# Performance work log

Hardware: AMD Instinct MI355X
Metric: run time of the kernel (lower is better)

The kernel has to match this reference:

```python
"""Hybrid decoder trunk: DEPTH layers, each a single adaLN-modulated mixer sub-layer with DeepNorm post-LayerNorm.

Each layer runs three causal token mixers in parallel on the same modulated, normalised input h:
  A) stick-breaking attention (8 heads x 64), strictly causal, no softmax, no positional encoding;
  B) HGRN2 gated linear recurrence with 128x128 state expansion (4 heads), chunkwise form, layer-wise forget-gate lower bound;
  C) short gated depthwise width-3 causal convolution (512 channels).
All branch inputs, per-branch SiLU gate paths and the three per-channel merge gates come from ONE combined input projection.
Each branch is projected to D_MODEL, the three are merged by sigmoid gates, then one output projection.
Residual: x <- LayerNorm(alpha * x + (1 + gate_c) * y), alpha = (2*DEPTH)^(1/4).

Inputs:  x (BATCH, SEQ, D_MODEL), c (BATCH, D_MODEL), per-layer parameters stacked on a leading DEPTH axis.
Output:  (BATCH, SEQ, D_MODEL).
"""
import jax
import jax.numpy as jnp
from jax import lax
import numpy as np

D_MODEL = 1024
BATCH = 8
SEQ = 2048
DEPTH = 2

SB_HEADS = 8
SB_HEAD_DIM = 64
SB_WIDTH = SB_HEADS * SB_HEAD_DIM
SB_BLOCK = 128
HG_HEADS = 4
HG_HEAD_DIM = 128
HG_WIDTH = HG_HEADS * HG_HEAD_DIM
HG_CHUNK = 64
CONV_WIDTH = 512
CONV_K = 3
N_BRANCH = 3
IN_COLS = 4 * SB_WIDTH + 4 * HG_WIDTH + 4 * CONV_WIDTH + N_BRANCH * D_MODEL
LN_EPS = 1e-5
RMS_EPS = 1e-6


def _standardize(x):
    """Parameter-free LayerNorm over the last axis, float32 statistics, returns float32."""
    xf = x.astype(jnp.float32)
    mu = jnp.mean(xf, axis=-1, keepdims=True)
    xc = xf - mu
    var = jnp.mean(xc * xc, axis=-1, keepdims=True)
    return xc * lax.rsqrt(var + LN_EPS)


def _stick_breaking(q, k, v):
    """q, k, v: (B, S, H, dh). Returns (B, S, H, dh) float32.
    A[t,s] = sigmoid(z_ts) * prod_{s<j<t} (1 - sigmoid(z_tj)), s < t, z = q.k / sqrt(dh)."""
    B, S, H, dh = q.shape
    scale = dh ** -0.5
    qf = q.astype(jnp.float32)
    kf = k.astype(jnp.float32)
    vf = v.astype(jnp.float32)
    outs = []
    for blk in range(S // SB_BLOCK):
        t0 = blk * SB_BLOCK
        t1 = t0 + SB_BLOCK
        z = jnp.einsum('bthd,bshd->bhts', qf[:, t0:t1], kf[:, :t1]) * scale
        mask = jnp.arange(t1)[None, :] < (t0 + jnp.arange(SB_BLOCK))[:, None]
        log_1m_beta = jnp.where(mask, -jax.nn.softplus(z), 0.0)
        log_surv = lax.cumsum(log_1m_beta, axis=3, reverse=True) - log_1m_beta
        a = jnp.where(mask, jnp.exp(jax.nn.log_sigmoid(z) + log_surv), 0.0)
        outs.append(jnp.einsum('bhts,bshd->bthd', a, vf[:, :t1]))
    return jnp.concatenate(outs, axis=1)


def _hgrn2(q, f_pre, i_in, lb):
    """q, f_pre: (B,S,H,dk); i_in: (B,S,H,dv); lb: (H,dk) lower bound.
    f = lb + (1-lb) sigmoid(f_pre); S_t = diag(f_t) S_{t-1} + (1-f_t) i_t^T; o_t = S_t^T q_t.
    Chunkwise: exact in-chunk decays, recurrent state carried across chunks. Returns (B,S,H,dv) float32."""
    B, S, H, dk = q.shape
    dv = i_in.shape[-1]
    n_chunks = S // HG_CHUNK
    f = lb + (1.0 - lb) * jax.nn.sigmoid(f_pre.astype(jnp.float32))
    k = 1.0 - f
    g = jnp.log(f)

    def to_chunks(a):
        return a.reshape(B, n_chunks, HG_CHUNK, H, a.shape[-1]).transpose(1, 0, 3, 2, 4)

    qc = to_chunks(q.astype(jnp.float32))
    kc = to_chunks(k)
    vc = to_chunks(i_in.astype(jnp.float32))
    bc = jnp.cumsum(to_chunks(g), axis=3)
    causal = jnp.tril(jnp.ones((HG_CHUNK, HG_CHUNK), dtype=bool))

    def step(state, inp):
        q_c, k_c, v_c, b_c = inp
        inter = jnp.einsum('bhtd,bhde->bhte', q_c * jnp.exp(b_c), state)
        diff = b_c[:, :, :, None, :] - b_c[:, :, None, :, :]
        decay = jnp.exp(jnp.where(causal[:, :, None], diff, -jnp.inf))
        scores = jnp.einsum('bhtsd,bhsd->bhts', q_c[:, :, :, None, :] * decay, k_c)
        intra = jnp.einsum('bhts,bhse->bhte', scores, v_c)
        b_end = b_c[:, :, -1, :]
        k_dec = k_c * jnp.exp(b_end[:, :, None, :] - b_c)
        new_state = jnp.exp(b_end)[..., None] * state + jnp.einsum('bhsd,bhse->bhde', k_dec, v_c)
        return new_state, inter + intra

    state0 = jnp.zeros((B, H, dk, dv), jnp.float32)
    _, o = lax.scan(step, state0, (qc, kc, vc, bc))
    return o.transpose(1, 0, 3, 2, 4).reshape(B, S, H, dv)


def _short_conv(u, w):
    """Causal depthwise conv over positions. u: (B,S,C), w: (K,C). y_t = sum_k w[k] u_{t-K+1+k}."""
    ch = u.shape[-1]
    return lax.conv_general_dilated(
        u, w[:, None, :].astype(u.dtype), window_strides=(1,), padding=[(CONV_K - 1, 0)],
        dimension_numbers=('NWC', 'WIO', 'NWC'), feature_group_count=ch)


def setup_inputs(seed: int = 0) -> dict:
    key = jax.random.key(seed)
    ks = jax.random.split(key, 12)
    beta = (8.0 * DEPTH) ** -0.25

    def nrm(k, shape, scale):
        return jax.random.normal(k, shape, jnp.float32) * scale

    return {
        "x": nrm(ks[0], (BATCH, SEQ, D_MODEL), 1.0),
        "c": nrm(ks[1], (BATCH, D_MODEL), 1.0),
        "w_mod": nrm(ks[2], (DEPTH, D_MODEL, 3 * D_MODEL), 0.2 * D_MODEL ** -0.5),
        "b_mod": nrm(ks[3], (DEPTH, 3 * D_MODEL), 0.01),
        "w_in": nrm(ks[4], (DEPTH, D_MODEL, IN_COLS), D_MODEL ** -0.5),
        "conv_w": nrm(ks[5], (DEPTH, CONV_K, CONV_WIDTH), CONV_K ** -0.5),
        "hgrn_norm_w": 1.0 + nrm(ks[6], (DEPTH, HG_HEAD_DIM), 0.02),
        "lower_bounds": nrm(ks[7], (DEPTH, HG_WIDTH), 0.1),
        "w_branch": nrm(ks[8], (DEPTH, N_BRANCH, SB_WIDTH, D_MODEL), beta * SB_WIDTH ** -0.5),
        "w_out": nrm(ks[9], (DEPTH, D_MODEL, D_MODEL), beta * D_MODEL ** -0.5),
        "ln_g": 1.0 + nrm(ks[10], (DEPTH, D_MODEL), 0.02),
        "ln_b": nrm(ks[11], (DEPTH, D_MODEL), 0.02),
    }


def reference(x, c, w_mod, b_mod, w_in, conv_w, hgrn_norm_w, lower_bounds, w_branch, w_out, ln_g, ln_b):
    B, S, D = x.shape
    dt = x.dtype
    alpha = (2.0 * DEPTH) ** 0.25
    p = jax.nn.softmax(lower_bounds.astype(jnp.float32), axis=0)
    lbs = jnp.cumsum(p, axis=0) - p[0:1]
    sizes = [SB_WIDTH] * 4 + [HG_WIDTH] * 4 + [CONV_WIDTH] * 4 + [D_MODEL] * N_BRANCH
    splits = np.cumsum(sizes[:-1]).tolist()

    for l in range(DEPTH):
        mod = (c @ w_mod[l] + b_mod[l])[:, None, :]
        shift, scale, gate = jnp.split(mod.astype(jnp.float32), 3, axis=-1)
        h = (_standardize(x) * (1.0 + scale) + shift).astype(dt)

        proj = h @ w_in[l]
        (q_a, k_a, v_a, z_a, q_b, f_b, i_b, z_b,
         pre_c, post_c, u_c, z_c, g_a, g_b, g_c) = jnp.split(proj, splits, axis=-1)

        o_a = _stick_breaking(q_a.reshape(B, S, SB_HEADS, SB_HEAD_DIM),
                              k_a.reshape(B, S, SB_HEADS, SB_HEAD_DIM),
                              v_a.reshape(B, S, SB_HEADS, SB_HEAD_DIM)).reshape(B, S, SB_WIDTH)
        y_a = (o_a * jax.nn.silu(z_a.astype(jnp.float32))).astype(dt)

        o_b = _hgrn2(jax.nn.silu(q_b).reshape(B, S, HG_HEADS, HG_HEAD_DIM),
                     f_b.reshape(B, S, HG_HEADS, HG_HEAD_DIM),
                     i_b.reshape(B, S, HG_HEADS, HG_HEAD_DIM),
                     lbs[l].reshape(HG_HEADS, HG_HEAD_DIM))
        o_b = o_b * lax.rsqrt(jnp.mean(o_b * o_b, axis=-1, keepdims=True) + RMS_EPS)
        o_b = (o_b * hgrn_norm_w[l].astype(jnp.float32)).reshape(B, S, HG_WIDTH)
        y_b = (o_b * jax.nn.silu(z_b.astype(jnp.float32))).astype(dt)

        y_c = post_c * _short_conv(pre_c * u_c, conv_w[l]) * jax.nn.silu(z_c)

        merged = (jax.nn.sigmoid(g_a) * (y_a @ w_branch[l, 0])
                  + jax.nn.sigmoid(g_b) * (y_b @ w_branch[l, 1])
                  + jax.nn.sigmoid(g_c) * (y_c.astype(dt) @ w_branch[l, 2]))
        y = (merged @ w_out[l]).astype(jnp.float32)

        r = alpha * x.astype(jnp.float32) + (1.0 + gate) * y
        x = (_standardize(r) * ln_g[l] + ln_b[l]).astype(dt)
    return x
```

## Files before the change

kernel.hip:

```cpp
#include <hip/hip_runtime.h>
#include <hip/hip_cooperative_groups.h>
#include <cstdio>
#include <cstdint>
namespace cg = cooperative_groups;

#define LAS __attribute__((address_space(3)))
typedef unsigned short bf16_t;
typedef short bf16x8 __attribute__((ext_vector_type(8)));
typedef short s16x4 __attribute__((ext_vector_type(4)));
typedef float f32x2 __attribute__((ext_vector_type(2)));
typedef float f32x4 __attribute__((ext_vector_type(4)));
typedef float f32x16 __attribute__((ext_vector_type(16)));
typedef unsigned u32x2 __attribute__((ext_vector_type(2)));
typedef unsigned u32x4 __attribute__((ext_vector_type(4)));

constexpr int D_MODEL = 1024, BATCH = 8, SEQ = 2048, DEPTH = 2, M_TOK = BATCH * SEQ;
constexpr int IN_COLS = 9216, MIX_COLS = 6144;
constexpr int PITCH = 7168;
constexpr size_t PITCHB = (size_t)PITCH * 2;
constexpr int C_QA = 0, C_KA = 512, C_VA = 1024, C_ZA = 1536, C_QB = 2048, C_FB = 2560, C_IB = 3072, C_ZB = 3584, C_PRE = 4096, C_POST = 4608, C_U = 5120, C_ZC = 5632, C_H = 6144;
constexpr int C_MERGED = 4096;
constexpr float LN_EPS = 1e-5f, RMS_EPS = 1e-6f;
constexpr float LOG2E = 1.4426950408889634f;
constexpr float QSCALE = 0.125f * LOG2E;
constexpr float ALPHA = 1.4142135623730951f;

constexpr size_t WS_CTL = 0, CTL_BYTES = 65536;
constexpr size_t WS_MOD = 65536;
constexpr size_t WS_DEND = 256u << 10;
constexpr size_t WS_WIN = 1u << 20;
constexpr size_t WIN_L = (size_t)IN_COLS * 1024 * 2;
constexpr size_t WS_WB = WS_WIN + WIN_L;
constexpr size_t WB_L = (size_t)3 * 1024 * 1024 * 2;
constexpr size_t WS_WO = WS_WB + WB_L;
constexpr size_t WO_L = (size_t)1024 * 1024 * 2;
constexpr size_t WS_ACT = WS_WO + WO_L;
constexpr size_t WS_U = WS_ACT + (size_t)M_TOK * PITCHB;
constexpr size_t WS_X = WS_U + (size_t)32 * 32 * 128 * 128 * 2;
constexpr size_t WS_MODP = WS_X + 3 * 524288;
constexpr size_t WS_END = WS_MODP + (size_t)4 * DEPTH * BATCH * 3072 * 4;
constexpr size_t CTL_PANEL = 16384;

constexpr int LDS_BYTES = 147456;
constexpr int NTHREADS = 512;

struct Params {
    const float* x; const float* c; const float* w_mod; const float* b_mod; const float* w_in; const float* conv_w; const float* hgrn_norm_w;
    const float* lower_bounds; const float* w_branch; const float* w_out; const float* ln_g; const float* ln_b; float* out; unsigned char* ws;
};

typedef __bf16 bf16x2_t __attribute__((ext_vector_type(2)));
__device__ __forceinline__ unsigned cvt_pk_bf16(float lo, float hi) { const f32x2 v = {lo, hi}; const bf16x2_t b = __builtin_convertvector(v, bf16x2_t); return __builtin_bit_cast(unsigned, b); }
__device__ __forceinline__ float bf_lo(unsigned w) { return __uint_as_float(w << 16); }
__device__ __forceinline__ float bf_hi(unsigned w) { return __uint_as_float(w & 0xffff0000u); }
__device__ __forceinline__ float bf2f(bf16_t v) { return __uint_as_float((unsigned)v << 16); }
__device__ __forceinline__ float ex2(float v) { return __builtin_amdgcn_exp2f(v); }
__device__ __forceinline__ float lg2(float v) { return __builtin_amdgcn_logf(v); }
__device__ __forceinline__ float sigmoidf_(float v) { return __builtin_amdgcn_rcpf(1.0f + ex2(-v * LOG2E)); }
__device__ __forceinline__ float siluf_(float v) { return v * sigmoidf_(v); }
__device__ __forceinline__ float wave_sum(float v) {
#pragma unroll
    for (int o = 1; o < 64; o <<= 1) v += __shfl_xor(v, o);
    return v;
}
__device__ __forceinline__ int fresh_tid() { int t = threadIdx.x; asm volatile("" : "+v"(t)); return t; }
__device__ __forceinline__ int crow(int r, int hi) { return (r & 3) + 8 * (r >> 2) + 4 * hi; }

namespace pg8 {
constexpr int BM = 256, BK = 64, HALF = 128, HTB = HALF * BK * 2, STAGE_BYTES = 8 * HTB;
__device__ __forceinline__ int lds_byte(int r, int c) { const int st = (r >> 4) * 2 + (c >> 5), rr = r & 15, cc = c & 31, ob = rr * 64 + cc * 2; return st * 1024 + (ob ^ (((ob >> 9) & 1) << 5)); }
__device__ __forceinline__ void stage_rc(int b, int& R, int& C) { const int st = b / 1024, sb = b % 1024, swz = sb ^ (((sb >> 9) & 1) << 5); R = (st >> 1) * 16 + swz / 64; C = (st & 1) * 32 + (swz % 64) / 2; }
__device__ __forceinline__ int perm32(int rho) { const int n = rho >> 4, i = rho & 15; return 8 * (i >> 2) + 4 * n + (i & 3); }

// ... 70 lines not shown
#pragma unroll
                    for (int n = 0; n < 2; ++n) acc[a][b][m][n] = (f32x4){0.f, 0.f, 0.f, 0.f};
        cur = nxt; cA = nA; cB = nB; ++ui;
        if (wr == 1) PG8_BAR;
    }
    PG8_WAIT_V(0);
    PG8_BAR;
    if constexpr (Epi::AFTER_DRAIN) E.fused(acc, cur, wr, wc, fr, fq, lds, wid, lane);
#undef PG8_SA
#undef PG8_SB
#undef PG8_STAGE
#undef PG8_LDA
#undef PG8_LDB
#undef PG8_MMA
#undef PG8_WAIT_V
#undef PG8_WAIT_L
#undef PG8_BAR
#undef PG8_SCHED
}
}

struct SchedP1 {
    const char* A; const char* B; int G, vcu;
    __device__ __forceinline__ bool next(int i, pg8::Unit& u) const {
        const int U = i * G + vcu; if (U >= 64 * 24) return false;
        u.pm = 8 * ((U >> 5) & 7) + (U & 7); u.pn = 4 * (U >> 8) + ((U & 31) >> 3); u.j = 0; u.nt = 16;
        u.a = A + (size_t)u.pm * 256 * PITCHB; u.b = B + (size_t)u.pn * 256 * 2048; return true;
    }
};
struct SchedP3 {
    const char* ACTb; const char* Wg; const char* Wb; int G, vcu;
    __device__ __forceinline__ bool next(int i, pg8::Unit& u) const {
        const int T = vcu + (i / 6) * G; if (T >= 256) return false;
        const int s = i % 6; u.pm = 8 * (T >> 5) + (T & 7); u.pn = (T & 31) >> 3; u.j = s;
        const int j = s >> 1;
        if ((s & 1) == 0) { u.nt = 16; u.a = ACTb + (size_t)u.pm * 256 * PITCHB + C_H * 2; u.b = Wg + (size_t)(1024 * j + 256 * u.pn) * 2048; }
        else { u.nt = 8; u.a = ACTb + (size_t)u.pm * 256 * PITCHB + (size_t)(C_ZA + 2048 * j) * 2; u.b = Wb + (size_t)(1024 * j + 256 * u.pn) * 2048; }
        return true;
    }
};
struct SchedP4 {
    const char* ACTb; const char* Wo; int G, vcu;
    __device__ __forceinline__ bool next(int i, pg8::Unit& u) const {
        const int T = vcu + i * G; if (T >= 256) return false;
        u.pm = 8 * (T >> 5) + (T & 7); u.pn = (T & 31) >> 3; u.j = 0; u.nt = 16;
        u.a = ACTb + (size_t)u.pm * 256 * PITCHB + C_MERGED * 2; u.b = Wo + (size_t)(256 * u.pn) * 2048; return true;
    }
};

struct EpiP1 {
    static constexpr bool PERM = true, AFTER_DRAIN = false;
    bf16_t* ACT;
    __device__ __forceinline__ void operator()(const f32x4 (&acc)[2][2][4][2], const pg8::Unit& u, int wr, int wc, int fr, int fq) const {
        const int grp = u.pn >> 1;
        const int kind = (grp == 0) ? 1 : ((grp == 3 || grp == 4 || grp == 7 || grp == 11) ? 2 : 0);
        const int row0 = u.pm * 256 + wr * 64 + fr, col0 = u.pn * 256 + wc * 32 + 8 * fq;
#pragma unroll
        for (int ai = 0; ai < 2; ++ai)
#pragma unroll
            for (int m = 0; m < 4; ++m) { bf16_t* rowp = ACT + (size_t)(row0 + ai * 128 + m * 16) * PITCH + col0;
#pragma unroll
                for (int bj = 0; bj < 2; ++bj) { f32x4 v0 = acc[ai][bj][m][0], v1 = acc[ai][bj][m][1];
                    if (kind == 1) { v0 = v0 * QSCALE; v1 = v1 * QSCALE; }
                    else if (kind == 2) {
#pragma unroll
                        for (int e = 0; e < 4; ++e) { v0[e] = siluf_(v0[e]); v1[e] = siluf_(v1[e]); } }
                    u32x4 w; w.x = cvt_pk_bf16(v0[0], v0[1]); w.y = cvt_pk_bf16(v0[2], v0[3]); w.z = cvt_pk_bf16(v1[0], v1[1]); w.w = cvt_pk_bf16(v1[2], v1[3]);
                    *(u32x4*)(rowp + bj * 128) = w; } }
    }
};
struct EpiP3 {
    static constexpr bool PERM = true, AFTER_DRAIN = false;
    unsigned char* ACTb;
    __device__ __forceinline__ void operator()(const f32x4 (&acc)[2][2][4][2], const pg8::Unit& u, int wr, int wc, int fr, int fq) const {
        const int s = u.j, j = s >> 1;
        const int row0 = u.pm * 256 + wr * 64 + fr, cl0 = wc * 32 + 8 * fq;
        const unsigned toff = 512u * (unsigned)u.pn, soff = 5120u + 512u * (unsigned)u.pn, moff = (unsigned)(C_MERGED + 256 * u.pn) * 2u;
        if ((s & 1) == 0) {
#pragma unroll
            for (int ai = 0; ai < 2; ++ai)
#pragma unroll
                for (int m = 0; m < 4; ++m) { unsigned char* rowp = ACTb + (size_t)(row0 + ai * 128 + m * 16) * PITCHB;
#pragma unroll
                    for (int bj = 0; bj < 2; ++bj) { const f32x4 v0 = acc[ai][bj][m][0], v1 = acc[ai][bj][m][1];
                        u32x4 w; w.x = cvt_pk_bf16(v0[0], v0[1]); w.y = cvt_pk_bf16(v0[2], v0[3]); w.z = cvt_pk_bf16(v1[0], v1[1]); w.w = cvt_pk_bf16(v1[2], v1[3]);
                        *(u32x4*)(rowp + soff + (cl0 + bj * 128) * 2) = w; } }
        } else {
#pragma unroll
            for (int ai = 0; ai < 2; ++ai) {
                u32x4 gq[4][2], tq[4][2];
#pragma unroll
                for (int m = 0; m < 4; ++m) { unsigned char* rowp = ACTb + (size_t)(row0 + ai * 128 + m * 16) * PITCHB;
#pragma unroll
                    for (int bj = 0; bj < 2; ++bj) { gq[m][bj] = *(const u32x4*)(rowp + soff + (cl0 + bj * 128) * 2); if (j > 0) tq[m][bj] = *(const u32x4*)(rowp + toff + (cl0 + bj * 128) * 2); } }
#pragma unroll
                for (int m = 0; m < 4; ++m) { unsigned char* rowp = ACTb + (size_t)(row0 + ai * 128 + m * 16) * PITCHB;
#pragma unroll
                    for (int bj = 0; bj < 2; ++bj) { const f32x4 v0 = acc[ai][bj][m][0], v1 = acc[ai][bj][m][1]; const u32x4 g = gq[m][bj];
                        f32x4 t0 = (f32x4){sigmoidf_(bf_lo(g.x)) * v0[0], sigmoidf_(bf_hi(g.x)) * v0[1], sigmoidf_(bf_lo(g.y)) * v0[2], sigmoidf_(bf_hi(g.y)) * v0[3]};
                        f32x4 t1 = (f32x4){sigmoidf_(bf_lo(g.z)) * v1[0], sigmoidf_(bf_hi(g.z)) * v1[1], sigmoidf_(bf_lo(g.w)) * v1[2], sigmoidf_(bf_hi(g.w)) * v1[3]};
                        if (j > 0) { const u32x4 tv = tq[m][bj];
                            t0 = t0 + (f32x4){bf_lo(tv.x), bf_hi(tv.x), bf_lo(tv.y), bf_hi(tv.y)}; t1 = t1 + (f32x4){bf_lo(tv.z), bf_hi(tv.z), bf_lo(tv.w), bf_hi(tv.w)}; }
                        u32x4 w; w.x = cvt_pk_bf16(t0[0], t0[1]); w.y = cvt_pk_bf16(t0[2], t0[3]); w.z = cvt_pk_bf16(t1[0], t1[1]); w.w = cvt_pk_bf16(t1[2], t1[3]);
                        if (j < 2) *(u32x4*)(rowp + toff + (cl0 + bj * 128) * 2) = w; else *(u32x4*)(rowp + moff + (cl0 + bj * 128) * 2) = w;
                    } }
            }
        }
    }
};
// ... 67 lines not shown
#pragma unroll
                for (int n = 0; n < 2; ++n) gv[bj][n] = *(const f32x4*)(gp + col0 + bj * 128 + n * 16) + 1.0f;
#pragma unroll
            for (int ai = 0; ai < 2; ++ai)
#pragma unroll
                for (int m = 0; m < 4; ++m) { const size_t off = (size_t)(row0 + ai * 128 + m * 16) * D_MODEL + col0;
#pragma unroll
                    for (int bj = 0; bj < 2; ++bj)
#pragma unroll
                        for (int n = 0; n < 2; ++n) { const f32x4 xv = *(const f32x4*)(xprev + off + bj * 128 + n * 16); acc[ai][bj][m][n] = xv * ALPHA + gv[bj][n] * acc[ai][bj][m][n]; }
                    asm volatile("" : "+v"(acc[ai][0][m][0]), "+v"(acc[ai][0][m][1]), "+v"(acc[ai][1][m][0]), "+v"(acc[ai][1][m][1]));
                    if (m & 1) asm volatile("" ::: "memory"); }
        }
        st1.run(acc, u, wr, wc, fr, fq, lds, wid, lane);
        {
            f32x4 lg[2][2], lb[2][2];
#pragma unroll
            for (int bj = 0; bj < 2; ++bj)
#pragma unroll
                for (int n = 0; n < 2; ++n) { lg[bj][n] = *(const f32x4*)(lng + col0 + bj * 128 + n * 16); lb[bj][n] = *(const f32x4*)(lnb + col0 + bj * 128 + n * 16); }
#pragma unroll
            for (int ai = 0; ai < 2; ++ai)
#pragma unroll
                for (int m = 0; m < 4; ++m) { const int r = ai * 128 + wr * 64 + m * 16 + fr; const f32x2 sr = St[r]; const size_t off = (size_t)(u.pm * 256 + r) * D_MODEL + col0;
#pragma unroll
                    for (int bj = 0; bj < 2; ++bj)
#pragma unroll
                        for (int n = 0; n < 2; ++n) { const f32x4 x1 = (acc[ai][bj][m][n] - sr.x) * sr.y * lg[bj][n] + lb[bj][n]; acc[ai][bj][m][n] = x1; *(f32x4*)(out + off + bj * 128 + n * 16) = x1; }
                    asm volatile("" : "+v"(acc[ai][0][m][0]), "+v"(acc[ai][0][m][1]), "+v"(acc[ai][1][m][0]), "+v"(acc[ai][1][m][1]));
                    asm volatile("" ::: "memory"); }
        }
        if (modn) {
            st2.run(acc, u, wr, wc, fr, fq, lds, wid, lane);
            const float* mp = modn + (size_t)bidx * 3072;
            f32x4 sc[2][2], sh[2][2];
#pragma unroll
            for (int bj = 0; bj < 2; ++bj)
#pragma unroll
                for (int n = 0; n < 2; ++n) { sh[bj][n] = *(const f32x4*)(mp + col0 + bj * 128 + n * 16); sc[bj][n] = *(const f32x4*)(mp + 1024 + col0 + bj * 128 + n * 16) + 1.0f; }
#pragma unroll
            for (int ai = 0; ai < 2; ++ai)
#pragma unroll
                for (int m = 0; m < 4; ++m) { const int r = ai * 128 + wr * 64 + m * 16 + fr; const f32x2 sr = St[r]; bf16_t* hp = ACT + (size_t)(u.pm * 256 + r) * PITCH + C_H + col0;
#pragma unroll
                    for (int bj = 0; bj < 2; ++bj)
#pragma unroll
                        for (int n = 0; n < 2; ++n) { const f32x4 hv = (acc[ai][bj][m][n] - sr.x) * sr.y * sc[bj][n] + sh[bj][n];
                            u32x2 w; w.x = cvt_pk_bf16(hv[0], hv[1]); w.y = cvt_pk_bf16(hv[2], hv[3]); *(u32x2*)(hp + bj * 128 + n * 16) = w; }
                    asm volatile("" ::: "memory"); }
        }
    }
};

__device__ __forceinline__ void transpose_item(const float* W, int N, bf16_t* WT, int ldw, LAS float* scr, int item, int lane) {
    const int nblk = N / 32, kb = item / nblk, nb = item % nblk, k0 = 64 * kb, n0 = 32 * nb;
    const int kr = lane >> 3, n4 = (lane & 7) * 4;
    f32x4 v[8];
#pragma unroll
    for (int i = 0; i < 8; ++i) v[i] = *(const f32x4*)(W + (size_t)(k0 + 8 * i + kr) * N + n0 + n4);
#pragma unroll
    for (int i = 0; i < 8; ++i) { LAS float* d = scr + (8 * i + kr) * 33 + n4; d[0] = v[i].x; d[1] = v[i].y; d[2] = v[i].z; d[3] = v[i].w; }
    asm volatile("s_waitcnt lgkmcnt(0)" ::: "memory");
    const int c = lane & 7;
#pragma unroll
    for (int j = 0; j < 4; ++j) { const int n = (lane >> 3) + 8 * j; const LAS float* s = scr + (8 * c) * 33 + n;
        u32x4 o; o.x = cvt_pk_bf16(s[0 * 33], s[1 * 33]); o.y = cvt_pk_bf16(s[2 * 33], s[3 * 33]); o.z = cvt_pk_bf16(s[4 * 33], s[5 * 33]); o.w = cvt_pk_bf16(s[6 * 33], s[7 * 33]);
        *(u32x4*)(WT + (size_t)(n0 + n) * ldw + k0 + 8 * c) = o; }
    asm volatile("s_waitcnt lgkmcnt(0)" ::: "memory");
}

__device__ __forceinline__ void row_standardize(f32x4 (&v)[4]) {
    float s = 0.f;
#pragma unroll
    for (int j = 0; j < 4; ++j) s += (v[j].x + v[j].y) + (v[j].z + v[j].w);
    const float mean = wave_sum(s) * (1.f / D_MODEL); float s2 = 0.f;
#pragma unroll
    for (int j = 0; j < 4; ++j) { v[j] = v[j] - mean; s2 += (v[j].x * v[j].x + v[j].y * v[j].y) + (v[j].z * v[j].z + v[j].w * v[j].w); }
    const float rstd = __builtin_amdgcn_rsqf(wave_sum(s2) * (1.f / D_MODEL) + LN_EPS);
#pragma unroll
    for (int j = 0; j < 4; ++j) v[j] = v[j] * rstd;
}
__device__ __forceinline__ void write_h_row(const f32x4 (&v)[4], const float* modb, bf16_t* hrow, int lane) {
#pragma unroll
    for (int j = 0; j < 4; ++j) { const int col = 4 * (lane + 64 * j);
        const f32x4 sh = *(const f32x4*)(modb + col), sc = *(const f32x4*)(modb + 1024 + col);
        const f32x4 h = v[j] * (sc + 1.0f) + sh;
        u32x2 w; w.x = cvt_pk_bf16(h.x, h.y); w.y = cvt_pk_bf16(h.z, h.w);
        *(u32x2*)(hrow + col) = w; }
}

typedef short v4i16_t __attribute__((ext_vector_type(4)));
__device__ __forceinline__ s16x4 vtr(const LAS bf16_t* p) { return __builtin_bit_cast(s16x4, __builtin_amdgcn_ds_read_tr16_b64_v4i16((LAS v4i16_t*)p)); }
constexpr float STICK_DEAD = -44.0f;
__device__ __forceinline__ void attn_unit(LAS unsigned char* lds, bf16_t* ACT, int b, int h, int qb) {
    const int tid = fresh_tid(), lane = tid & 63, r32 = lane & 31, hi = lane >> 5;
    const int wid = __builtin_amdgcn_readfirstlane(tid >> 6);
    bf16_t* base = ACT + (size_t)b * SEQ * PITCH;
    const int tq0 = qb * 256 + wid * 32, tq = tq0 + r32;
    LAS bf16_t* Kw = (LAS bf16_t*)(lds + wid * 9728);
    LAS bf16_t* Vw = Kw + 32 * 72;
    LAS float* stg = (LAS float*)(lds + wid * 9728);
    bf16x8 qr[4];
#pragma unroll
    for (int d0 = 0; d0 < 4; ++d0) qr[d0] = *(const bf16x8*)(base + (size_t)tq * PITCH + C_QA + h * 64 + d0 * 16 + hi * 8);
    f32x16 o0, o1;
#pragma unroll
    for (int r = 0; r < 16; ++r) { o0[r] = 0.f; o1[r] = 0.f; }
    float R = 0.f;
    const int srow = lane >> 3, sch = lane & 7;
    const bf16_t* kg = base + (size_t)srow * PITCH + C_KA + h * 64 + sch * 8;
    const bf16_t* vg = base + (size_t)srow * PITCH + C_VA + h * 64 + sch * 8;
    const LAS bf16_t* vb = Vw + (4 * hi + ((lane & 15) >> 2)) * 80 + 16 * ((lane >> 4) & 1) + 4 * (lane & 3);
    u32x4 kreg[4], vreg[4];
    int kb = tq0;
#pragma unroll
    for (int i = 0; i < 4; ++i) { kreg[i] = *(const u32x4*)(kg + (size_t)(kb + 8 * i) * PITCH); vreg[i] = *(const u32x4*)(vg + (size_t)(kb + 8 * i) * PITCH); }
    for (;;) {
#pragma unroll
        for (int i = 0; i < 4; ++i) { *(LAS u32x4*)(Kw + (srow + 8 * i) * 72 + sch * 8) = kreg[i]; *(LAS u32x4*)(Vw + (srow + 8 * i) * 80 + sch * 8) = vreg[i]; }
        const int kbn = kb - 32;
// ... 168 lines not shown
#pragma unroll
                for (int ks = 0; ks < 8; ++ks) {
                    const bf16x8 a = *(const LAS bf16x8*)(Q1 + (32 * tb + r32) * 136 + 16 * ks + 8 * hi);
                    const bf16x8 bb = *(const LAS bf16x8*)(ST + (32 * eb + r32) * 136 + 16 * ks + 8 * hi);
                    o = __builtin_amdgcn_mfma_f32_32x32x16_bf16(a, bb, o, 0, 0, 0);
                }
            }
            if (wid < 4) {
                const int stb = wid & 1, ssb = wid >> 1;
                f32x16 sc;
#pragma unroll
                for (int r = 0; r < 16; ++r) sc[r] = 0.f;
                if (!(stb == 0 && ssb == 1)) {
#pragma unroll
                    for (int ks = 0; ks < 8; ++ks) {
                        const bf16x8 a = *(const LAS bf16x8*)(Q2 + (32 * stb + r32) * 136 + 16 * ks + 8 * hi);
                        const bf16x8 bb = *(const LAS bf16x8*)(K2 + (32 * ssb + r32) * 136 + 16 * ks + 8 * hi);
                        sc = __builtin_amdgcn_mfma_f32_32x32x16_bf16(a, bb, sc, 0, 0, 0);
                    }
                }
#pragma unroll
                for (int r = 0; r < 16; ++r) { const int t = 32 * stb + crow(r, hi), s = 32 * ssb + r32;
                    const float v = (s <= t) ? sc[r] : 0.f;
                    Pm[t * 72 + s] = (bf16_t)(cvt_pk_bf16(v, 0.f) & 0xffffu); }
            }
            __syncthreads();
            unsigned zz[8];
#pragma unroll
            for (int i = 0; i < 8; ++i) zz[i] = *(const unsigned*)(base + (size_t)(c * 64 + 8 * wid + i) * PITCH + C_ZB + 2 * lane);
#pragma unroll
            for (int ks = 0; ks < 4; ++ks) {
                const bf16x8 a = *(const LAS bf16x8*)(Pm + (32 * tb + r32) * 72 + 16 * ks + 8 * hi);
                const bf16x8 bb = *(const LAS bf16x8*)(VT + (32 * eb + r32) * 72 + 16 * ks + 8 * hi);
                o = __builtin_amdgcn_mfma_f32_32x32x16_bf16(a, bb, o, 0, 0, 0);
            }
#pragma unroll
            for (int r = 0; r < 16; ++r) OT[(32 * tb + crow(r, hi)) * 132 + 32 * eb + r32] = o[r];
            __syncthreads();
            {
                const f32x2 nwv = *(const f32x2*)(nw + 2 * lane);
#pragma unroll
                for (int i = 0; i < 8; ++i) { const int t = 8 * wid + i;
                    const f32x2 v = *(const LAS f32x2*)(OT + t * 132 + 2 * lane);
                    const float ss = wave_sum(v.x * v.x + v.y * v.y);
                    const float rstd = __builtin_amdgcn_rsqf(ss * (1.0f / 128.0f) + RMS_EPS);
                    unsigned* zp = (unsigned*)(base + (size_t)(c * 64 + t) * PITCH + C_ZB + 2 * lane);
                    *zp = cvt_pk_bf16(v.x * rstd * nwv.x * bf_lo(zz[i]), v.y * rstd * nwv.y * bf_hi(zz[i])); }
            }
        }
    }
    __syncthreads();
}

__device__ __forceinline__ void conv_item(bf16_t* ACT, const float* cw, int item) {
    const int tid = fresh_tid(), cgp = tid & 63, sub = tid >> 6;
    const int m0 = item * 64 + sub * 8, ch = cgp * 8;
    float w0[8], w1[8], w2[8];
#pragma unroll
    for (int e = 0; e < 8; ++e) { w0[e] = cw[ch + e]; w1[e] = cw[512 + ch + e]; w2[e] = cw[1024 + ch + e]; }
    float p1[8], p2[8];
#pragma unroll
    for (int e = 0; e < 8; ++e) { p1[e] = 0.f; p2[e] = 0.f; }
    if ((m0 % SEQ) != 0) {
        const bf16_t* r2 = ACT + (size_t)(m0 - 2) * PITCH + ch; const bf16_t* r1 = ACT + (size_t)(m0 - 1) * PITCH + ch;
        const u32x4 a2 = *(const u32x4*)(r2 + C_PRE), u2 = *(const u32x4*)(r2 + C_U), a1 = *(const u32x4*)(r1 + C_PRE), u1 = *(const u32x4*)(r1 + C_U);
        p2[0] = bf_lo(a2.x) * bf_lo(u2.x); p2[1] = bf_hi(a2.x) * bf_hi(u2.x); p2[2] = bf_lo(a2.y) * bf_lo(u2.y); p2[3] = bf_hi(a2.y) * bf_hi(u2.y);
        p2[4] = bf_lo(a2.z) * bf_lo(u2.z); p2[5] = bf_hi(a2.z) * bf_hi(u2.z); p2[6] = bf_lo(a2.w) * bf_lo(u2.w); p2[7] = bf_hi(a2.w) * bf_hi(u2.w);
        p1[0] = bf_lo(a1.x) * bf_lo(u1.x); p1[1] = bf_hi(a1.x) * bf_hi(u1.x); p1[2] = bf_lo(a1.y) * bf_lo(u1.y); p1[3] = bf_hi(a1.y) * bf_hi(u1.y);
        p1[4] = bf_lo(a1.z) * bf_lo(u1.z); p1[5] = bf_hi(a1.z) * bf_hi(u1.z); p1[6] = bf_lo(a1.w) * bf_lo(u1.w); p1[7] = bf_hi(a1.w) * bf_hi(u1.w);
    }
#pragma unroll
    for (int i = 0; i < 8; ++i) {
        bf16_t* rp = ACT + (size_t)(m0 + i) * PITCH + ch;
        const u32x4 a = *(const u32x4*)(rp + C_PRE), uu = *(const u32x4*)(rp + C_U), po = *(const u32x4*)(rp + C_POST), zz = *(const u32x4*)(rp + C_ZC);
        float pu[8], pv[8], zv[8];
        pu[0] = bf_lo(a.x) * bf_lo(uu.x); pu[1] = bf_hi(a.x) * bf_hi(uu.x); pu[2] = bf_lo(a.y) * bf_lo(uu.y); pu[3] = bf_hi(a.y) * bf_hi(uu.y);
        pu[4] = bf_lo(a.z) * bf_lo(uu.z); pu[5] = bf_hi(a.z) * bf_hi(uu.z); pu[6] = bf_lo(a.w) * bf_lo(uu.w); pu[7] = bf_hi(a.w) * bf_hi(uu.w);
        pv[0] = bf_lo(po.x); pv[1] = bf_hi(po.x); pv[2] = bf_lo(po.y); pv[3] = bf_hi(po.y); pv[4] = bf_lo(po.z); pv[5] = bf_hi(po.z); pv[6] = bf_lo(po.w); pv[7] = bf_hi(po.w);
        zv[0] = bf_lo(zz.x); zv[1] = bf_hi(zz.x); zv[2] = bf_lo(zz.y); zv[3] = bf_hi(zz.y); zv[4] = bf_lo(zz.z); zv[5] = bf_hi(zz.z); zv[6] = bf_lo(zz.w); zv[7] = bf_hi(zz.w);
        float y[8];
#pragma unroll
        for (int e = 0; e < 8; ++e) { y[e] = pv[e] * (w0[e] * p2[e] + w1[e] * p1[e] + w2[e] * pu[e]) * zv[e]; p2[e] = p1[e]; p1[e] = pu[e]; }
        u32x4 w; w.x = cvt_pk_bf16(y[0], y[1]); w.y = cvt_pk_bf16(y[2], y[3]); w.z = cvt_pk_bf16(y[4], y[5]); w.w = cvt_pk_bf16(y[6], y[7]);
        *(u32x4*)(rp + C_ZC) = w;
    }
}

__device__ __forceinline__ void convert_weights(const Params& P, int l, LAS unsigned char* lds, int gw, int NGW, int wid, int lane) {
    LAS float* scr = (LAS float*)(lds + wid * 16384);
    unsigned char* ws = P.ws;
    constexpr int I_IN = 16 * (IN_COLS / 32), I_B = 8 * 32, I_O = 16 * 32, I_L = I_IN + 3 * I_B + I_O;
    for (int it = gw; it < I_L; it += NGW) {
        int r = it;
        if (r < I_IN) { transpose_item(P.w_in + (size_t)l * 1024 * IN_COLS, IN_COLS, (bf16_t*)(ws + WS_WIN), 1024, scr, r, lane); continue; } r -= I_IN;
        if (r < 3 * I_B) { const int j = r / I_B; transpose_item(P.w_branch + (size_t)(l * 3 + j) * 512 * 1024, 1024, (bf16_t*)(ws + WS_WB) + (size_t)j * 1024 * 1024, 1024, scr, r % I_B, lane); continue; } r -= 3 * I_B;
        transpose_item(P.w_out + (size_t)l * 1024 * 1024, 1024, (bf16_t*)(ws + WS_WO), 1024, scr, r, lane);
    }
}

typedef const __attribute__((address_space(4))) Params* KParamsPtr;
#define XB_TMO      128
#define XB_XCNT(j)  (256  + 64 * (j))
#define XB_XSUB(j)  (1280 + 64 * (j))
#define XB_XGEN(j)  (2304 + 64 * (j))
#define XB_TOP      3328
#define XB_TOPGEN   3392
#define XCD_BAR_WORDS 3456
#define XB_SPIN_CAP (1u << 22)
__device__ __forceinline__ unsigned xb_ld(unsigned* p)              { return __hip_atomic_load(p, __ATOMIC_RELAXED, __HIP_MEMORY_SCOPE_AGENT); }
__device__ __forceinline__ unsigned xb_add(unsigned* p, unsigned v) { return __hip_atomic_fetch_add(p, v, __ATOMIC_RELAXED, __HIP_MEMORY_SCOPE_AGENT); }
__device__ __forceinline__ unsigned xb_xcc_id() { return (unsigned)__builtin_amdgcn_s_getreg((3 << 11) | 20) & 0xFu; }
#define XB_SPIN(cond, bar) do { unsigned _sp = 0; while (cond) { __builtin_amdgcn_s_sleep(1); \
    if ((++_sp & 255u) == 0u) { if (xb_ld(&(bar)[XB_TMO])) break; if (_sp > XB_SPIN_CAP) { atomicAdd(&(bar)[XB_TMO], 1u); break; } } } } while (0)
__device__ __forceinline__ void xcd_barrier_complete(unsigned* bar, unsigned x, unsigned& nloc, unsigned& nx) {
    const unsigned G = gridDim.x * gridDim.y * gridDim.z;
    unsigned sum, cnt, mine, sp = 0u;
    for (;;) {
        sum = 0u; cnt = 0u; mine = 0u;
#pragma unroll
        for (unsigned j = 0; j < 16; ++j) { const unsigned c = xb_ld(&bar[XB_XCNT(j)]); sum += c; cnt += (c > 0u) ? 1u : 0u; mine = (j == x) ? c : mine; }
        if (sum == G) break;
        __builtin_amdgcn_s_sleep(1);
        if ((++sp & 255u) == 0u) { if (xb_ld(&bar[XB_TMO])) break; if (sp > XB_SPIN_CAP) { atomicAdd(&bar[XB_TMO], 1u); break; } }
    }
    nloc = mine > 0u ? mine : 1u; nx = cnt > 0u ? cnt : 1u;
}
__device__ __forceinline__ void xcd_barrier(unsigned* bar, volatile LAS unsigned* st) {
    asm volatile("s_waitcnt vmcnt(0)" ::: "memory");
    __syncthreads();
    if (threadIdx.x == 0) {
        __builtin_amdgcn_s_waitcnt(0);
        const unsigned x = xb_xcc_id();
        unsigned nloc = st[0], nx = st[1];
        if (nloc == 0u) { xcd_barrier_complete(bar, x, nloc, nx); st[0] = nloc; st[1] = nx; }
        const unsigned old = xb_add(&bar[XB_XSUB(x)], 1u);
        const unsigned gen = old / nloc;
        if (old + 1u == (gen + 1u) * nloc) {
            __builtin_amdgcn_fence(__ATOMIC_RELEASE, "agent");
            asm volatile("s_waitcnt vmcnt(0)" ::: "memory");
            const unsigned og = xb_add(&bar[XB_TOP], 1u);
            const unsigned tg = og / nx;
            if (og + 1u == (tg + 1u) * nx) xb_add(&bar[XB_TOPGEN], 1u);
            else XB_SPIN(xb_ld(&bar[XB_TOPGEN]) == tg, bar);
            __builtin_amdgcn_fence(__ATOMIC_ACQUIRE, "agent");
            xb_add(&bar[XB_XGEN(x)], 1u);
            asm volatile("s_waitcnt vmcnt(0)" ::: "memory");
        } else {
// ... 199 lines not shown
```

Measured before the change: 1.263 ms.

## Fuse conv-branch elementwise products into input-projection GEMM epilogue via weight column permutation

```diff
diff --git a/kernel.hip b/kernel.hip
--- a/kernel.hip
+++ b/kernel.hip
@@ -18,7 +18,7 @@
 constexpr int IN_COLS = 9216, MIX_COLS = 6144;
 constexpr int PITCH = 7168;
 constexpr size_t PITCHB = (size_t)PITCH * 2;
-constexpr int C_QA = 0, C_KA = 512, C_VA = 1024, C_ZA = 1536, C_QB = 2048, C_FB = 2560, C_IB = 3072, C_ZB = 3584, C_PRE = 4096, C_POST = 4608, C_U = 5120, C_ZC = 5632, C_H = 6144;
+constexpr int C_QA = 0, C_KA = 512, C_VA = 1024, C_ZA = 1536, C_QB = 2048, C_FB = 2560, C_IB = 3072, C_ZB = 3584, C_PU = 4096  , C_PZ = 4608  , C_ZC = 5632  , C_H = 6144;
 constexpr int C_MERGED = 4096;
 constexpr float LN_EPS = 1e-5f, RMS_EPS = 1e-6f;
 constexpr float LOG2E = 1.4426950408889634f;
@@ -195,9 +195,25 @@
     static constexpr bool PERM = true, AFTER_DRAIN = false;
     bf16_t* ACT;
     __device__ __forceinline__ void operator()(const f32x4 (&acc)[2][2][4][2], const pg8::Unit& u, int wr, int wc, int fr, int fq) const {
+        const int row0 = u.pm * 256 + wr * 64 + fr;
+        if (u.pn >= 16) {
+            const int T = u.pn - 16, col0 = (T < 4 ? C_PU + 128 * T : C_PZ + 128 * (T - 4)) + wc * 32 + 8 * fq;
+#pragma unroll
+            for (int ai = 0; ai < 2; ++ai)
+#pragma unroll
+                for (int m = 0; m < 4; ++m) { bf16_t* rowp = ACT + (size_t)(row0 + ai * 128 + m * 16) * PITCH + col0;
+                    f32x4 v0 = acc[ai][1][m][0], v1 = acc[ai][1][m][1];
+                    if (T >= 4) {
+#pragma unroll
+                        for (int e = 0; e < 4; ++e) { v0[e] = siluf_(v0[e]); v1[e] = siluf_(v1[e]); } }
+                    v0 = v0 * acc[ai][0][m][0]; v1 = v1 * acc[ai][0][m][1];
+                    u32x4 w; w.x = cvt_pk_bf16(v0[0], v0[1]); w.y = cvt_pk_bf16(v0[2], v0[3]); w.z = cvt_pk_bf16(v1[0], v1[1]); w.w = cvt_pk_bf16(v1[2], v1[3]);
+                    *(u32x4*)rowp = w; }
+            return;
+        }
         const int grp = u.pn >> 1;
-        const int kind = (grp == 0) ? 1 : ((grp == 3 || grp == 4 || grp == 7 || grp == 11) ? 2 : 0);
-        const int row0 = u.pm * 256 + wr * 64 + fr, col0 = u.pn * 256 + wc * 32 + 8 * fq;
+        const int kind = (grp == 0) ? 1 : ((grp == 3 || grp == 4 || grp == 7) ? 2 : 0);
+        const int col0 = u.pn * 256 + wc * 32 + 8 * fq;
 #pragma unroll
         for (int ai = 0; ai < 2; ++ai)
 #pragma unroll
@@ -371,8 +387,10 @@
     }
 };
 
-__device__ __forceinline__ void transpose_item(const float* W, int N, bf16_t* WT, int ldw, LAS float* scr, int item, int lane) {
+__device__ __forceinline__ void transpose_item(const float* W, int N, bf16_t* WT, int ldw, LAS float* scr, int item, int lane, bool conv_perm = false) {
     const int nblk = N / 32, kb = item / nblk, nb = item % nblk, k0 = 64 * kb, n0 = 32 * nb;
+    int d0 = n0;
+    if (conv_perm && n0 >= 4096 && n0 < 6144) { const int g = (n0 - 4096) >> 9, ch0 = (n0 - 4096) & 511; d0 = 4096 + 256 * ((ch0 >> 7) + ((g & 1) ? 4 : 0)) + 128 * (g >> 1) + (ch0 & 127); }
     const int kr = lane >> 3, n4 = (lane & 7) * 4;
     f32x4 v[8];
 #pragma unroll
@@ -384,7 +402,7 @@
 #pragma unroll
     for (int j = 0; j < 4; ++j) { const int n = (lane >> 3) + 8 * j; const LAS float* s = scr + (8 * c) * 33 + n;
         u32x4 o; o.x = cvt_pk_bf16(s[0 * 33], s[1 * 33]); o.y = cvt_pk_bf16(s[2 * 33], s[3 * 33]); o.z = cvt_pk_bf16(s[4 * 33], s[5 * 33]); o.w = cvt_pk_bf16(s[6 * 33], s[7 * 33]);
-        *(u32x4*)(WT + (size_t)(n0 + n) * ldw + k0 + 8 * c) = o; }
+        *(u32x4*)(WT + (size_t)(d0 + n) * ldw + k0 + 8 * c) = o; }
     asm volatile("s_waitcnt lgkmcnt(0)" ::: "memory");
 }
 
@@ -659,6 +677,9 @@
     __syncthreads();
 }
 
+__device__ __forceinline__ void unpack8(const u32x4 a, float (&o)[8]) {
+    o[0] = bf_lo(a.x); o[1] = bf_hi(a.x); o[2] = bf_lo(a.y); o[3] = bf_hi(a.y); o[4] = bf_lo(a.z); o[5] = bf_hi(a.z); o[6] = bf_lo(a.w); o[7] = bf_hi(a.w);
+}
 __device__ __forceinline__ void conv_item(bf16_t* ACT, const float* cw, int item) {
     const int tid = fresh_tid(), cgp = tid & 63, sub = tid >> 6;
     const int m0 = item * 64 + sub * 8, ch = cgp * 8;
@@ -669,27 +690,20 @@
 #pragma unroll
     for (int e = 0; e < 8; ++e) { p1[e] = 0.f; p2[e] = 0.f; }
     if ((m0 % SEQ) != 0) {
-        const bf16_t* r2 = ACT + (size_t)(m0 - 2) * PITCH + ch; const bf16_t* r1 = ACT + (size_t)(m0 - 1) * PITCH + ch;
-        const u32x4 a2 = *(const u32x4*)(r2 + C_PRE), u2 = *(const u32x4*)(r2 + C_U), a1 = *(const u32x4*)(r1 + C_PRE), u1 = *(const u32x4*)(r1 + C_U);
-        p2[0] = bf_lo(a2.x) * bf_lo(u2.x); p2[1] = bf_hi(a2.x) * bf_hi(u2.x); p2[2] = bf_lo(a2.y) * bf_lo(u2.y); p2[3] = bf_hi(a2.y) * bf_hi(u2.y);
-        p2[4] = bf_lo(a2.z) * bf_lo(u2.z); p2[5] = bf_hi(a2.z) * bf_hi(u2.z); p2[6] = bf_lo(a2.w) * bf_lo(u2.w); p2[7] = bf_hi(a2.w) * bf_hi(u2.w);
-        p1[0] = bf_lo(a1.x) * bf_lo(u1.x); p1[1] = bf_hi(a1.x) * bf_hi(u1.x); p1[2] = bf_lo(a1.y) * bf_lo(u1.y); p1[3] = bf_hi(a1.y) * bf_hi(u1.y);
-        p1[4] = bf_lo(a1.z) * bf_lo(u1.z); p1[5] = bf_hi(a1.z) * bf_hi(u1.z); p1[6] = bf_lo(a1.w) * bf_lo(u1.w); p1[7] = bf_hi(a1.w) * bf_hi(u1.w);
-    }
+        unpack8(*(const u32x4*)(ACT + (size_t)(m0 - 2) * PITCH + C_PU + ch), p2);
+        unpack8(*(const u32x4*)(ACT + (size_t)(m0 - 1) * PITCH + C_PU + ch), p1);
+    }
+    u32x4 pa[8], pzv[8];
+#pragma unroll
+    for (int i = 0; i < 8; ++i) { const bf16_t* rp = ACT + (size_t)(m0 + i) * PITCH + ch; pa[i] = *(const u32x4*)(rp + C_PU); pzv[i] = *(const u32x4*)(rp + C_PZ); }
 #pragma unroll
     for (int i = 0; i < 8; ++i) {
-        bf16_t* rp = ACT + (size_t)(m0 + i) * PITCH + ch;
-        const u32x4 a = *(const u32x4*)(rp + C_PRE), uu = *(const u32x4*)(rp + C_U), po = *(const u32x4*)(rp + C_POST), zz = *(const u32x4*)(rp + C_ZC);
-        float pu[8], pv[8], zv[8];
-        pu[0] = bf_lo(a.x) * bf_lo(uu.x); pu[1] = bf_hi(a.x) * bf_hi(uu.x); pu[2] = bf_lo(a.y) * bf_lo(uu.y); pu[3] = bf_hi(a.y) * bf_hi(uu.y);
-        pu[4] = bf_lo(a.z) * bf_lo(uu.z); pu[5] = bf_hi(a.z) * bf_hi(uu.z); pu[6] = bf_lo(a.w) * bf_lo(uu.w); pu[7] = bf_hi(a.w) * bf_hi(uu.w);
-        pv[0] = bf_lo(po.x); pv[1] = bf_hi(po.x); pv[2] = bf_lo(po.y); pv[3] = bf_hi(po.y); pv[4] = bf_lo(po.z); pv[5] = bf_hi(po.z); pv[6] = bf_lo(po.w); pv[7] = bf_hi(po.w);
-        zv[0] = bf_lo(zz.x); zv[1] = bf_hi(zz.x); zv[2] = bf_lo(zz.y); zv[3] = bf_hi(zz.y); zv[4] = bf_lo(zz.z); zv[5] = bf_hi(zz.z); zv[6] = bf_lo(zz.w); zv[7] = bf_hi(zz.w);
-        float y[8];
-#pragma unroll
-        for (int e = 0; e < 8; ++e) { y[e] = pv[e] * (w0[e] * p2[e] + w1[e] * p1[e] + w2[e] * pu[e]) * zv[e]; p2[e] = p1[e]; p1[e] = pu[e]; }
+        float pu[8], pz[8], y[8];
+        unpack8(pa[i], pu); unpack8(pzv[i], pz);
+#pragma unroll
+        for (int e = 0; e < 8; ++e) { y[e] = pz[e] * (w0[e] * p2[e] + w1[e] * p1[e] + w2[e] * pu[e]); p2[e] = p1[e]; p1[e] = pu[e]; }
         u32x4 w; w.x = cvt_pk_bf16(y[0], y[1]); w.y = cvt_pk_bf16(y[2], y[3]); w.z = cvt_pk_bf16(y[4], y[5]); w.w = cvt_pk_bf16(y[6], y[7]);
-        *(u32x4*)(rp + C_ZC) = w;
+        *(u32x4*)(ACT + (size_t)(m0 + i) * PITCH + C_ZC + ch) = w;
     }
 }
 
@@ -699,7 +713,7 @@
     constexpr int I_IN = 16 * (IN_COLS / 32), I_B = 8 * 32, I_O = 16 * 32, I_L = I_IN + 3 * I_B + I_O;
     for (int it = gw; it < I_L; it += NGW) {
         int r = it;
-        if (r < I_IN) { transpose_item(P.w_in + (size_t)l * 1024 * IN_COLS, IN_COLS, (bf16_t*)(ws + WS_WIN), 1024, scr, r, lane); continue; } r -= I_IN;
+        if (r < I_IN) { transpose_item(P.w_in + (size_t)l * 1024 * IN_COLS, IN_COLS, (bf16_t*)(ws + WS_WIN), 1024, scr, r, lane, true); continue; } r -= I_IN;
         if (r < 3 * I_B) { const int j = r / I_B; transpose_item(P.w_branch + (size_t)(l * 3 + j) * 512 * 1024, 1024, (bf16_t*)(ws + WS_WB) + (size_t)j * 1024 * 1024, 1024, scr, r % I_B, lane); continue; } r -= 3 * I_B;
         transpose_item(P.w_out + (size_t)l * 1024 * 1024, 1024, (bf16_t*)(ws + WS_WO), 1024, scr, r, lane);
     }
```

Measured after the change: 1.239 ms. About the same (-1.9%).
